# Performance work log

Measured on AMD Instinct MI355X. Metric: run time of the kernel, lower is better.

## Reference

```python
"""Two layers of a chunk-causal hybrid streaming-encoder trunk.

Each layer is one sandwich-normalised mixer sub-layer:
    h = RMSNorm_pre(x)
    z = h @ W_in   (one combined projection; columns partitioned among all mixers)
    A: banded chunk attention (own chunk + 8 previous chunks of 64 frames) with a
       learned per-head relative-position bias indexed by clipped distance,
       times a SiLU gate path
    B: short gated conv  B * dwconv3_causal(C * h_b), times a SiLU gate path
    C: chunked gMLP spatial gating  u * (W_s LN(v) + b) over 128-frame chunks,
       W_s lower-triangular per channel group, times a SiLU gate path
    each branch -> D_MODEL via its own projection, merged by per-channel sigmoid
    gates computed from h, then one output projection W_out
    x <- x + RMSNorm_post(merged @ W_out)
Input  x: (BATCH, SEQ, D_MODEL) float32; per-layer parameters stacked over DEPTH.
Output: (BATCH, SEQ, D_MODEL).
"""
import jax, jax.numpy as jnp
from jax import lax
import numpy as np

D_MODEL = 2048
BATCH = 8
SEQ = 2048
DEPTH = 2

CHUNK = 64
N_PREV_CHUNKS = 8
BAND = (N_PREV_CHUNKS + 1) * CHUNK

D_ATT = D_MODEL // 2
N_HEADS_A = 16
HEAD_DIM_A = D_ATT // N_HEADS_A
MAX_REL = 256
N_REL = CHUNK + MAX_REL

D_CONV = D_MODEL // 2
CONV_WIDTH = 3

D_SGU = D_MODEL // 2
SGU_CHUNK = 128
N_GROUPS_C = 8
GROUP_CH = D_SGU // N_GROUPS_C

N_BRANCH = 3
EPS = 1e-6
NEG_INF = -1e30

SPLIT_SIZES = (D_ATT, D_ATT, D_ATT, D_ATT,
               D_CONV, D_CONV, D_CONV, D_CONV,
               D_SGU, D_SGU, D_SGU,
               N_BRANCH * D_MODEL)
IN_COLS = sum(SPLIT_SIZES)


def _rms_norm(x, g):
    xf = x.astype(jnp.float32)
    r = lax.rsqrt(jnp.mean(xf * xf, axis=-1, keepdims=True) + EPS)
    return (xf * r * g.astype(jnp.float32)).astype(x.dtype)


def _layer_norm(x, g, b):
    xf = x.astype(jnp.float32)
    mu = jnp.mean(xf, axis=-1, keepdims=True)
    var = jnp.mean(jnp.square(xf - mu), axis=-1, keepdims=True)
    y = (xf - mu) * lax.rsqrt(var + EPS) * g.astype(jnp.float32) + b.astype(jnp.float32)
    return y.astype(x.dtype)


def _band_bias(rel_bias):
    q_idx = jnp.arange(CHUNK)[:, None]
    k_idx = jnp.arange(BAND)[None, :]
    dist = q_idx + N_PREV_CHUNKS * CHUNK - k_idx
    idx = jnp.clip(dist, -(CHUNK - 1), MAX_REL) + (CHUNK - 1)
    return rel_bias[:, idx].astype(jnp.float32)


def _chunk_band_attention(q, k, v, rel_bias):
    b, s, h, dh = q.shape
    n_chunks = s // CHUNK
    pad = N_PREV_CHUNKS * CHUNK
    kp = jnp.pad(k, ((0, 0), (pad, 0), (0, 0), (0, 0)))
    vp = jnp.pad(v, ((0, 0), (pad, 0), (0, 0), (0, 0)))
    qc = q.reshape(b, n_chunks, CHUNK, h, dh).transpose(1, 0, 2, 3, 4)
    bias = _band_bias(rel_bias)
    scale = HEAD_DIM_A ** -0.5
    k_off = jnp.arange(BAND)

    def one_chunk(args):
        c, qb = args
        start = c * CHUNK
        kb = lax.dynamic_slice_in_dim(kp, start, BAND, axis=1)
        vb = lax.dynamic_slice_in_dim(vp, start, BAND, axis=1)
        sc = jnp.einsum('bqhd,bkhd->bhqk', qb, kb).astype(jnp.float32) * scale + bias
        valid = (start - pad + k_off) >= 0
        sc = jnp.where(valid[None, None, None, :], sc, NEG_INF)
        p = jax.nn.softmax(sc, axis=-1).astype(vb.dtype)
        return jnp.einsum('bhqk,bkhd->bqhd', p, vb)

    out = lax.map(one_chunk, (jnp.arange(n_chunks), qc))
    return out.transpose(1, 0, 2, 3, 4).reshape(b, s, h * dh)


def _causal_dwconv(x, w):
    return lax.conv_general_dilated(
        x, w[:, None, :].astype(x.dtype), window_strides=(1,),
        padding=[(CONV_WIDTH - 1, 0)], dimension_numbers=('NWC', 'WIO', 'NWC'),
        feature_group_count=x.shape[-1])


def _spatial_gating(u, v, ln_g, ln_b, sp_w, sp_b):
    b, s, _ = v.shape
    vn = _layer_norm(v, ln_g, ln_b)
    vg = vn.reshape(b, s // SGU_CHUNK, SGU_CHUNK, N_GROUPS_C, GROUP_CH)
    mask = jnp.tril(jnp.ones((SGU_CHUNK, SGU_CHUNK), dtype=sp_w.dtype))
    mixed = jnp.einsum('gts,bnsgc->bntgc', sp_w * mask, vg)
    mixed = mixed + sp_b.T[None, None, :, :, None]
    return u * mixed.reshape(b, s, D_SGU)


def _layer(x, pre_g, w_in, rel_bias, conv_w, ln_g, ln_b, sp_w, sp_b,
           w_a, w_b, w_c, w_out, post_g):
    b, s, _ = x.shape
    h = _rms_norm(x, pre_g)
    z = h @ w_in
    points = [int(p) for p in np.cumsum(SPLIT_SIZES)[:-1]]
    (q, k, v, g_a, gate_bb, gate_cc, h_b, g_b,
     u, v_c, g_c, m) = jnp.split(z, points, axis=-1)

    heads = lambda t: t.reshape(b, s, N_HEADS_A, HEAD_DIM_A)
    o_a = _chunk_band_attention(heads(q), heads(k), heads(v), rel_bias)
    y_a = (o_a * jax.nn.silu(g_a)) @ w_a

    o_b = gate_bb * _causal_dwconv(gate_cc * h_b, conv_w)
    y_b = (o_b * jax.nn.silu(g_b)) @ w_b

    o_c = _spatial_gating(jax.nn.gelu(u), jax.nn.gelu(v_c), ln_g, ln_b, sp_w, sp_b)
    y_c = (o_c * jax.nn.silu(g_c)) @ w_c

    gts = jax.nn.sigmoid(m.astype(jnp.float32)).astype(x.dtype)
    gt_a, gt_b, gt_c = jnp.split(gts, N_BRANCH, axis=-1)
    merged = gt_a * y_a + gt_b * y_b + gt_c * y_c
    y = merged @ w_out
    return x + _rms_norm(y, post_g)


def setup_inputs(seed: int = 0) -> dict:
    key = jax.random.key(seed)
    ks = jax.random.split(key, 16)
    L = DEPTH
    nrm = lambda k, shape, sc: jax.random.normal(k, shape, jnp.float32) * sc
    return {
        "x": nrm(ks[0], (BATCH, SEQ, D_MODEL), 1.0),
        "pre_norm": 1.0 + nrm(ks[1], (L, D_MODEL), 0.02),
        "w_in": nrm(ks[2], (L, D_MODEL, IN_COLS), D_MODEL ** -0.5),
        "rel_bias": nrm(ks[3], (L, N_HEADS_A, N_REL), 0.2),
        "conv_w": nrm(ks[4], (L, CONV_WIDTH, D_CONV), 0.5),
        "sgu_ln_g": 1.0 + nrm(ks[5], (L, D_SGU), 0.02),
        "sgu_ln_b": nrm(ks[6], (L, D_SGU), 0.02),
        "spatial_w": nrm(ks[7], (L, N_GROUPS_C, SGU_CHUNK, SGU_CHUNK), SGU_CHUNK ** -0.5),
        "spatial_b": 1.0 + nrm(ks[8], (L, N_GROUPS_C, SGU_CHUNK), 0.1),
        "w_branch_a": nrm(ks[9], (L, D_ATT, D_MODEL), D_ATT ** -0.5),
        "w_branch_b": nrm(ks[10], (L, D_CONV, D_MODEL), D_CONV ** -0.5),
        "w_branch_c": nrm(ks[11], (L, D_SGU, D_MODEL), D_SGU ** -0.5),
        "w_out": nrm(ks[12], (L, D_MODEL, D_MODEL), D_MODEL ** -0.5),
        "post_norm": 1.0 + nrm(ks[13], (L, D_MODEL), 0.02),
    }


def reference(x, pre_norm, w_in, rel_bias, conv_w, sgu_ln_g, sgu_ln_b,
              spatial_w, spatial_b, w_branch_a, w_branch_b, w_branch_c,
              w_out, post_norm):
    for i in range(DEPTH):
        x = _layer(x, pre_norm[i], w_in[i], rel_bias[i], conv_w[i],
                   sgu_ln_g[i], sgu_ln_b[i], spatial_w[i], spatial_b[i],
                   w_branch_a[i], w_branch_b[i], w_branch_c[i],
                   w_out[i], post_norm[i])
    return x
```

## Files before the change

### kernel.hip

```cpp
#include <hip/hip_runtime.h>
#include <hip/hip_cooperative_groups.h>
#include <cstdio>
#include <cstdint>
namespace cg = cooperative_groups;

#define LAS __attribute__((address_space(3)))
typedef unsigned short bf16_t;
typedef short bf16x8 __attribute__((ext_vector_type(8)));
typedef float f32x4 __attribute__((ext_vector_type(4)));
typedef float f32x2 __attribute__((ext_vector_type(2)));
typedef float f32x16 __attribute__((ext_vector_type(16)));
typedef unsigned u32x4 __attribute__((ext_vector_type(4)));
typedef unsigned u32x2 __attribute__((ext_vector_type(2)));
typedef __bf16 bf16x2_t __attribute__((ext_vector_type(2)));
typedef int i32x4 __attribute__((ext_vector_type(4)));

#ifndef MK_N_LAUNCHES
#define MK_N_LAUNCHES 1
#endif

constexpr int MT = 16384;
constexpr int SEQ = 2048;
constexpr int DM = 2048;
constexpr int NIN = 17408;
// ... 346 lines not shown
struct XcdBarrier {
    unsigned* bar; unsigned x;
    volatile LAS unsigned* st;
};

__device__ __forceinline__ XcdBarrier xcd_barrier_post(unsigned* bar, volatile LAS unsigned* st) {
    XcdBarrier b; b.bar = bar; b.x = xb_xcc_id(); b.st = st;
    if (threadIdx.x == 0) (void)xb_add(&bar[XB_XCNT(b.x)], 1u);
    return b;
}
__device__ __forceinline__ void xcd_barrier_complete(unsigned* bar, unsigned x, unsigned& nloc, unsigned& nx) {
    const unsigned G = gridDim.x * gridDim.y * gridDim.z;
    unsigned sum, cnt, mine, sp = 0u;
    for (;;) {
        sum = 0u; cnt = 0u; mine = 0u;
#pragma unroll
        for (unsigned j = 0; j < 16; ++j) { const unsigned c = xb_ld(&bar[XB_XCNT(j)]); sum += c; cnt += (c > 0u) ? 1u : 0u; mine = (j == x) ? c : mine; }
        if (sum == G) break;
        __builtin_amdgcn_s_sleep(1);
        if ((++sp & 255u) == 0u) { if (xb_ld(&bar[XB_TMO])) break; if (sp > XB_SPIN_CAP) { atomicAdd(&bar[XB_TMO], 1u); break; } }
    }
    nloc = mine > 0u ? mine : 1u; nx = cnt > 0u ? cnt : 1u;
}

__device__ __forceinline__ void xcd_barrier(const XcdBarrier& b) {
    asm volatile("s_waitcnt vmcnt(0)" ::: "memory");
    __syncthreads();
    if (threadIdx.x == 0) {
        unsigned* bar = b.bar;
        __builtin_amdgcn_s_waitcnt(0);
        unsigned nloc = b.st[0], nx = b.st[1];
        if (nloc == 0u) { xcd_barrier_complete(bar, b.x, nloc, nx); b.st[0] = nloc; b.st[1] = nx; }
        const unsigned old = xb_add(&bar[XB_XSUB(b.x)], 1u);
        const unsigned gen = old / nloc;
        if (old + 1u == (gen + 1u) * nloc) {
            __builtin_amdgcn_fence(__ATOMIC_RELEASE, "agent");
            asm volatile("s_waitcnt vmcnt(0)" ::: "memory");
            const unsigned og = xb_add(&bar[XB_TOP], 1u);
            const unsigned tg = og / nx;
            if (og + 1u == (tg + 1u) * nx) xb_add(&bar[XB_TOPGEN], 1u);
            else XB_SPIN(xb_ld(&bar[XB_TOPGEN]) == tg, bar);
            __builtin_amdgcn_fence(__ATOMIC_ACQUIRE, "agent");
            xb_add(&bar[XB_XGEN(b.x)], 1u);
            asm volatile("s_waitcnt vmcnt(0)" ::: "memory");
        } else {
            XB_SPIN(xb_ld(&bar[XB_XGEN(b.x)]) == gen, bar);
            __builtin_amdgcn_fence(__ATOMIC_ACQUIRE, "agent");
            asm volatile("s_waitcnt vmcnt(0)" ::: "memory");
        }
    }
    __syncthreads();
}

__device__ __forceinline__ void transpose_item(const float* __restrict__ W, int K, int N, bf16_t* __restrict__ WT, LAS float* scr, int item, int lane) {
    const int nblk = N / 32, kb = item / nblk, nb = item - kb * nblk, k0 = 64 * kb, n0 = 32 * nb;
    float tv[32];
#pragma unroll
    for (int i = 0; i < 32; ++i) { const int kk = 2 * i + (lane >> 5); tv[i] = W[(size_t)(k0 + kk) * N + n0 + (lane & 31)]; }
#pragma unroll
    for (int i = 0; i < 32; ++i) { const int kk = 2 * i + (lane >> 5); scr[kk * 33 + (lane & 31)] = tv[i]; }
    asm volatile("s_waitcnt lgkmcnt(0)" ::: "memory");
    const int c = lane & 7;
#pragma unroll
    for (int j = 0; j < 4; ++j) { const int n = (lane >> 3) + 8 * j; const LAS float* s = scr + (8 * c) * 33 + n;
        u32x4 o; o.x = pk2(s[0 * 33], s[1 * 33]); o.y = pk2(s[2 * 33], s[3 * 33]); o.z = pk2(s[4 * 33], s[5 * 33]); o.w = pk2(s[6 * 33], s[7 * 33]);
        *(u32x4*)(WT + (size_t)(n0 + n) * K + k0 + 8 * c) = o; }
    asm volatile("s_waitcnt lgkmcnt(0)" ::: "memory");
}

template <bool QUANT>
__device__ __forceinline__ void gate_weight_item(const float* __restrict__ W, int K, int N, unsigned char* __restrict__ W8, unsigned* colmax, int nbase, LAS float* scr, int item, int lane) {
    constexpr int NBG = NI8 / 32;
    const int kb = item / NBG, nb = item - kb * NBG, k0 = 64 * kb, n0 = nbase + 32 * nb;
    float tv[32];
#pragma unroll
    for (int i = 0; i < 32; ++i) { const int kk = 2 * i + (lane >> 5); tv[i] = W[(size_t)(k0 + kk) * N + n0 + (lane & 31)]; }
    if constexpr (!QUANT) {
        float mx = 0.f;
#pragma unroll
        for (int i = 0; i < 32; ++i) mx = fmaxf(mx, fabsf(tv[i]));
        mx = fmaxf(mx, __shfl_xor(mx, 32));
        if (lane < 32) atomicMax(colmax + (n0 - nbase) + lane, __float_as_uint(mx));
    } else {
        const float qs = 127.f / fmaxf(__uint_as_float(colmax[(n0 - nbase) + (lane & 31)]), 1e-30f);
#pragma unroll
        for (int i = 0; i < 32; ++i) { const int kk = 2 * i + (lane >> 5); scr[kk * 33 + (lane & 31)] = tv[i] * qs; }
        asm volatile("s_waitcnt lgkmcnt(0)" ::: "memory");
        const int n = lane >> 1, kh = (lane & 1) * 32;
        const LAS float* s = scr + kh * 33 + n;
        u32x4 o0, o1;
        o0.x = q8x4(s[0 * 33], s[1 * 33], s[2 * 33], s[3 * 33]);     o0.y = q8x4(s[4 * 33], s[5 * 33], s[6 * 33], s[7 * 33]);
        o0.z = q8x4(s[8 * 33], s[9 * 33], s[10 * 33], s[11 * 33]);   o0.w = q8x4(s[12 * 33], s[13 * 33], s[14 * 33], s[15 * 33]);
        o1.x = q8x4(s[16 * 33], s[17 * 33], s[18 * 33], s[19 * 33]); o1.y = q8x4(s[20 * 33], s[21 * 33], s[22 * 33], s[23 * 33]);
        o1.z = q8x4(s[24 * 33], s[25 * 33], s[26 * 33], s[27 * 33]); o1.w = q8x4(s[28 * 33], s[29 * 33], s[30 * 33], s[31 * 33]);
        unsigned char* dst = W8 + (size_t)(n0 - nbase + n) * K + k0 + kh;
        *(u32x4*)dst = o0; *(u32x4*)(dst + 16) = o1;
        asm volatile("s_waitcnt lgkmcnt(0)" ::: "memory");
    }
}

template <bool HAS_Y, bool WRITE_H>
__device__ __forceinline__ void row_pass(const float* __restrict__ xin, const bf16_t* __restrict__ Y, const float* __restrict__ post_g, float* xout,
                                         const float* __restrict__ pre_g, bf16_t* __restrict__ H, unsigned char* __restrict__ H8, float* __restrict__ HS, int gw, int NGW, int lane) {
    for (int row = gw; row < MT; row += NGW) {
        float xv[4][8];
#pragma unroll
        for (int j = 0; j < 4; ++j) { const int col = (j * 64 + lane) * 8; const f32x4 a = *(const f32x4*)(xin + (size_t)row * DM + col), b = *(const f32x4*)(xin + (size_t)row * DM + col + 4);
#pragma unroll
            for (int e = 0; e < 4; ++e) { xv[j][e] = a[e]; xv[j][4 + e] = b[e]; } }
        if constexpr (HAS_Y) {
            float yv[4][8]; float ss = 0.f;
#pragma unroll
            for (int j = 0; j < 4; ++j) { const int col = (j * 64 + lane) * 8; const u32x4 w = *(const u32x4*)(Y + (size_t)row * DM + col);
                yv[j][0] = bflo(w.x); yv[j][1] = bfhi(w.x); yv[j][2] = bflo(w.y); yv[j][3] = bfhi(w.y); yv[j][4] = bflo(w.z); yv[j][5] = bfhi(w.z); yv[j][6] = bflo(w.w); yv[j][7] = bfhi(w.w);
#pragma unroll
                for (int e = 0; e < 8; ++e) ss += yv[j][e] * yv[j][e]; }
            const float r = 1.0f / sqrtf(wave_sum(ss) * (1.0f / DM) + EPSN);
#pragma unroll
            for (int j = 0; j < 4; ++j) { const int col = (j * 64 + lane) * 8; const f32x4 ga = *(const f32x4*)(post_g + col), gb = *(const f32x4*)(post_g + col + 4);
#pragma unroll
                for (int e = 0; e < 4; ++e) { xv[j][e] += yv[j][e] * r * ga[e]; xv[j][4 + e] += yv[j][4 + e] * r * gb[e]; }
                *(f32x4*)(xout + (size_t)row * DM + col) = (f32x4){xv[j][0], xv[j][1], xv[j][2], xv[j][3]};
                *(f32x4*)(xout + (size_t)row * DM + col + 4) = (f32x4){xv[j][4], xv[j][5], xv[j][6], xv[j][7]}; }
        }
        if constexpr (WRITE_H) {
            float ss = 0.f;
#pragma unroll
            for (int j = 0; j < 4; ++j)
#pragma unroll
                for (int e = 0; e < 8; ++e) ss += xv[j][e] * xv[j][e];
            const float r = 1.0f / sqrtf(wave_sum(ss) * (1.0f / DM) + EPSN);
            float amax = 0.f;
#pragma unroll
            for (int j = 0; j < 4; ++j) { const int col = (j * 64 + lane) * 8; const f32x4 ga = *(const f32x4*)(pre_g + col), gb = *(const f32x4*)(pre_g + col + 4);
#pragma unroll
                for (int e = 0; e < 4; ++e) { xv[j][e] *= r * ga[e]; xv[j][4 + e] *= r * gb[e]; amax = fmaxf(amax, fmaxf(fabsf(xv[j][e]), fabsf(xv[j][4 + e]))); }
                u32x4 w; w.x = pk2(xv[j][0], xv[j][1]); w.y = pk2(xv[j][2], xv[j][3]); w.z = pk2(xv[j][4], xv[j][5]); w.w = pk2(xv[j][6], xv[j][7]);
                *(u32x4*)(H + (size_t)row * DM + col) = w; }
#pragma unroll
            for (int o = 1; o < 64; o <<= 1) amax = fmaxf(amax, __shfl_xor(amax, o));
            amax = fmaxf(amax, 1e-20f);
            const float qs = 127.f / amax;
            if (lane == 0) HS[row] = amax * (1.f / 127.f);
#pragma unroll
            for (int j = 0; j < 4; ++j) { const int col = (j * 64 + lane) * 8;
                u32x2 w8; w8.x = q8x4(xv[j][0] * qs, xv[j][1] * qs, xv[j][2] * qs, xv[j][3] * qs); w8.y = q8x4(xv[j][4] * qs, xv[j][5] * qs, xv[j][6] * qs, xv[j][7] * qs);
                *(u32x2*)(H8 + (size_t)row * DM + col) = w8; }
        }
    }
}

constexpr int ATP = 144;
constexpr int ATT_WAVE_LDS = 2 * 64 * ATP;
__device__ __forceinline__ void attn_item(const bf16_t* __restrict__ Q, const bf16_t* __restrict__ Kb, const bf16_t* __restrict__ VT, const bf16_t* __restrict__ GA,
                                          bf16_t* __restrict__ OA, const LAS float* btab, LAS unsigned char* wl, int b, int c, int h, int half, int lane) {
    const int r = lane & 31, hh = lane >> 5;
    const int rl = lane >> 3, cl = lane & 7;
    const int tokq = b * SEQ + c * 64 + half * 32;
    const int qloc = half * 32 + r;
    const int pr = (r & ~12) | ((r & 4) << 1) | ((r & 8) >> 1);
    const int jmin = c >= 8 ? 0 : 8 - c;
    const int tk0 = b * SEQ + (c - 8 + jmin) * 64;
    const bf16_t* kg = Kb + (size_t)(tk0 + rl) * DH + h * 64 + cl * 8;
    const bf16_t* vg = VT + (size_t)(h * 64 + rl) * PT + tk0 + cl * 8;
    LAS unsigned char* Kt = wl; LAS unsigned char* Vt = wl + 64 * ATP;
    const int stoff = rl * ATP + cl * 16;
    u32x4 kr[8], vr[8];
#pragma unroll
    for (int i = 0; i < 8; ++i) { kr[i] = *(const u32x4*)(kg + (size_t)(8 * i) * DH); vr[i] = *(const u32x4*)(vg + (size_t)(8 * i) * PT); }
    bf16x8 qf[4];
    { const bf16_t* qp = Q + (size_t)(tokq + r) * DH + h * 64 + 8 * hh;
#pragma unroll
      for (int d0 = 0; d0 < 4; ++d0) qf[d0] = *(const bf16x8*)(qp + d0 * 16); }
#pragma unroll
    for (int i = 0; i < 8; ++i) { *(LAS u32x4*)(Kt + stoff + 8 * i * ATP) = kr[i]; *(LAS u32x4*)(Vt + stoff + 8 * i * ATP) = vr[i]; }
    { const int adv = (jmin + 1 <= 8) ? 1 : 0; kg += (size_t)adv * 64 * DH; vg += adv * 64; }
#pragma unroll
    for (int i = 0; i < 8; ++i) { kr[i] = *(const u32x4*)(kg + (size_t)(8 * i) * DH); vr[i] = *(const u32x4*)(vg + (size_t)(8 * i) * PT); }
    f32x16 o0, o1;
#pragma unroll
    for (int i = 0; i < 16; ++i) { o0[i] = 0.f; o1[i] = 0.f; }
    float mrun = -1e30f, lrun = 0.f;
    const float cfar = btab[NREL - 1];
    const LAS unsigned char* kfp = Kt + pr * ATP + 16 * hh;
    const LAS unsigned char* vfp = Vt + r * ATP + 16 * hh;
    for (int j = jmin; j <= 8; ++j) {
        f32x16 s0, s1;
#pragma unroll
        for (int i = 0; i < 16; ++i) { s0[i] = 0.f; s1[i] = 0.f; }
#pragma unroll
        for (int d0 = 0; d0 < 4; ++d0) {
            const bf16x8 k0 = *(const LAS bf16x8*)(kfp + d0 * 32), k1 = *(const LAS bf16x8*)(kfp + 32 * ATP + d0 * 32);
            s0 = MFMA32(k0, qf[d0], s0); s1 = MFMA32(k1, qf[d0], s1);
        }
        if (j <= 3) {
#pragma unroll
            for (int i = 0; i < 16; ++i) { s0[i] += cfar; s1[i] += cfar; }
        } else {
            const int base = qloc + 64 * (8 - j) + 63 - 8 * hh;
#pragma unroll
            for (int i = 0; i < 16; ++i) {
                const int key = (i & 3) + 4 * ((i >> 2) & 1) + 16 * (i >> 3);
                int i0 = base - key, i1 = base - key - 32;
                i0 = i0 > NREL - 1 ? NREL - 1 : i0; i1 = i1 > NREL - 1 ? NREL - 1 : i1;
                s0[i] += btab[i0]; s1[i] += btab[i1];
            }
        }
        float tmax = fmaxf(s0[0], s1[0]);
#pragma unroll
        for (int i = 1; i < 16; ++i) tmax = fmaxf(tmax, fmaxf(s0[i], s1[i]));
        tmax = fmaxf(tmax, __shfl_xor(tmax, 32));
        const float mnew = fmaxf(mrun, tmax);
        const float alpha = __builtin_amdgcn_exp2f(mrun - mnew);
        mrun = mnew;
        float ls = 0.f;
#pragma unroll
        for (int i = 0; i < 16; ++i) { s0[i] = __builtin_amdgcn_exp2f(s0[i] - mnew); s1[i] = __builtin_amdgcn_exp2f(s1[i] - mnew); ls += s0[i] + s1[i]; }
        lrun = lrun * alpha + ls;
#pragma unroll
        for (int i = 0; i < 16; ++i) { o0[i] *= alpha; o1[i] *= alpha; }
#pragma unroll
        for (int s = 0; s < 2; ++s) {
            u32x4 pa, pb;
            pa.x = pk2(s0[8 * s + 0], s0[8 * s + 1]); pa.y = pk2(s0[8 * s + 2], s0[8 * s + 3]); pa.z = pk2(s0[8 * s + 4], s0[8 * s + 5]); pa.w = pk2(s0[8 * s + 6], s0[8 * s + 7]);
            pb.x = pk2(s1[8 * s + 0], s1[8 * s + 1]); pb.y = pk2(s1[8 * s + 2], s1[8 * s + 3]); pb.z = pk2(s1[8 * s + 4], s1[8 * s + 5]); pb.w = pk2(s1[8 * s + 6], s1[8 * s + 7]);
            const bf16x8 va0 = *(const LAS bf16x8*)(vfp + 32 * s), va1 = *(const LAS bf16x8*)(vfp + 32 * ATP + 32 * s);
            const bf16x8 vb0 = *(const LAS bf16x8*)(vfp + 64 + 32 * s), vb1 = *(const LAS bf16x8*)(vfp + 32 * ATP + 64 + 32 * s);
            o0 = MFMA32(va0, __builtin_bit_cast(bf16x8, pa), o0); o1 = MFMA32(va1, __builtin_bit_cast(bf16x8, pa), o1);
            o0 = MFMA32(vb0, __builtin_bit_cast(bf16x8, pb), o0); o1 = MFMA32(vb1, __builtin_bit_cast(bf16x8, pb), o1);
        }
#pragma unroll
        for (int i = 0; i < 8; ++i) { *(LAS u32x4*)(Kt + stoff + 8 * i * ATP) = kr[i]; *(LAS u32x4*)(Vt + stoff + 8 * i * ATP) = vr[i]; }
        { const int adv = (j + 2 <= 8) ? 1 : 0; kg += (size_t)adv * 64 * DH; vg += adv * 64; }
#pragma unroll
        for (int i = 0; i < 8; ++i) { kr[i] = *(const u32x4*)(kg + (size_t)(8 * i) * DH); vr[i] = *(const u32x4*)(vg + (size_t)(8 * i) * PT); }
    }
    const float l = lrun + __shfl_xor(lrun, 32);
    const float inv = 1.0f / l;
    LAS unsigned char* Ot = wl;
#pragma unroll
    for (int g = 0; g < 4; ++g) {
#pragma unroll
        for (int db = 0; db < 2; ++db) {
            const f32x16& o = db ? o1 : o0;
            u32x2 w; w.x = pk2(o[4 * g + 0] * inv, o[4 * g + 1] * inv); w.y = pk2(o[4 * g + 2] * inv, o[4 * g + 3] * inv);
            *(LAS u32x2*)(Ot + r * ATP + (db * 32 + 8 * g + 4 * hh) * 2) = w;
        }
    }
#pragma unroll
    for (int i = 0; i < 4; ++i) {
        const int row = rl + 8 * i;
        const size_t a = (size_t)(tokq + row) * DH + h * 64 + cl * 8;
        const u32x4 gg = *(const u32x4*)(GA + a);
        const u32x4 ov = *(const LAS u32x4*)(Ot + row * ATP + cl * 16);
        u32x4 w; w.x = pk2(bflo(ov.x) * bflo(gg.x), bfhi(ov.x) * bfhi(gg.x)); w.y = pk2(bflo(ov.y) * bflo(gg.y), bfhi(ov.y) * bfhi(gg.y));
        w.z = pk2(bflo(ov.z) * bflo(gg.z), bfhi(ov.z) * bfhi(gg.z)); w.w = pk2(bflo(ov.w) * bflo(gg.w), bfhi(ov.w) * bfhi(gg.w));
        *(u32x4*)(OA + a) = w;
    }
}

__device__ __forceinline__ void unpack8(const u32x4 w, float* v) { v[0] = bflo(w.x); v[1] = bfhi(w.x); v[2] = bflo(w.y); v[3] = bfhi(w.y); v[4] = bflo(w.z); v[5] = bfhi(w.z); v[6] = bflo(w.w); v[7] = bfhi(w.w); }
__device__ __forceinline__ void conv_unit(const bf16_t* __restrict__ BB, const bf16_t* __restrict__ CC, const bf16_t* __restrict__ HB, const bf16_t* __restrict__ GB,
                                          bf16_t* __restrict__ OB, const float* __restrict__ cw, int unit, int tid) {
    const int cgp = tid & 127, sub = tid >> 7, ch = cgp * 8;
    const int t0 = unit * 32 + sub * 8;
    float w0[8], w1[8], w2[8];
#pragma unroll
    for (int e = 0; e < 8; ++e) { w0[e] = cw[ch + e]; w1[e] = cw[DH + ch + e]; w2[e] = cw[2 * DH + ch + e]; }
    float p2[8], p1[8];
#pragma unroll
    for (int e = 0; e < 8; ++e) { p2[e] = 0.f; p1[e] = 0.f; }
    const int tpos = t0 & (SEQ - 1);
    if (tpos >= 2) { float a[8], b[8]; unpack8(*(const u32x4*)(CC + (size_t)(t0 - 2) * DH + ch), a); unpack8(*(const u32x4*)(HB + (size_t)(t0 - 2) * DH + ch), b);
#pragma unroll
        for (int e = 0; e < 8; ++e) p2[e] = a[e] * b[e]; }
    if (tpos >= 1) { float a[8], b[8]; unpack8(*(const u32x4*)(CC + (size_t)(t0 - 1) * DH + ch), a); unpack8(*(const u32x4*)(HB + (size_t)(t0 - 1) * DH + ch), b);
#pragma unroll
        for (int e = 0; e < 8; ++e) p1[e] = a[e] * b[e]; }
#pragma unroll
    for (int i = 0; i < 8; ++i) {
        const size_t off = (size_t)(t0 + i) * DH + ch;
        float a[8], b[8], g1[8], g2[8], o[8];
        unpack8(*(const u32x4*)(CC + off), a); unpack8(*(const u32x4*)(HB + off), b); unpack8(*(const u32x4*)(BB + off), g1); unpack8(*(const u32x4*)(GB + off), g2);
#pragma unroll
        for (int e = 0; e < 8; ++e) { const float cur = a[e] * b[e]; o[e] = g1[e] * (w0[e] * p2[e] + w1[e] * p1[e] + w2[e] * cur) * g2[e]; p2[e] = p1[e]; p1[e] = cur; }
        u32x4 w; w.x = pk2(o[0], o[1]); w.y = pk2(o[2], o[3]); w.z = pk2(o[4], o[5]); w.w = pk2(o[6], o[7]);
        *(u32x4*)(OB + off) = w;
    }
}

template <int tbA, int tbB>
__device__ __forceinline__ void sgu_groups(const bf16_t* __restrict__ VCT, const bf16_t* __restrict__ U, const bf16_t* __restrict__ GC, bf16_t* __restrict__ OC,
                                           const bf16_t* __restrict__ Wbf, const float* __restrict__ spb, const float* __restrict__ lng, const float* __restrict__ lnb,
                                           int tok0, int gh, int cb, int r, int hh, const LAS float* stat) {
    for (int gi = 0; gi < 4; ++gi) {
        const int g = gh * 4 + gi;
        const int ch = g * 128 + cb * 32 + r;
        const float gg = lng[ch], bb = lnb[ch];
        const bf16_t* ap = VCT + (size_t)ch * PT + tok0 + 8 * hh;
        const bf16_t* wp = Wbf + (size_t)g * 16384 + 8 * hh;
        constexpr int NSB = (tbB + 1) * 2, NSA = (tbA + 1) * 2;
        int so = 0; asm volatile("" : "+v"(so));
        u32x4 raw[NSB]; bf16x8 wB[NSB], wA[NSA];
#pragma unroll
        for (int k = 0; k < NSB; ++k) { raw[k] = *(const u32x4*)(ap + 16 * k); wB[k] = *(const bf16x8*)(wp + (size_t)(tbB * 32 + r) * 128 + 16 * k); }
#pragma unroll
        for (int k = 0; k < NSA; ++k) wA[k] = *(const bf16x8*)(wp + (size_t)(tbA * 32 + r) * 128 + 16 * k);
        f32x16 accA, accB;
#pragma unroll
        for (int i = 0; i < 16; ++i) { accA[i] = 0.f; accB[i] = 0.f; }
#pragma unroll
        for (int k = 0; k < NSB; ++k) {
            float v[8]; unpack8(raw[k], v);
#pragma unroll
            for (int jj = 0; jj < 8; ++jj) { const float mean = stat[(16 * k + 8 * hh + jj) * 2 + so], rstd = stat[(16 * k + 8 * hh + jj) * 2 + 1 + so]; v[jj] = (v[jj] - mean) * rstd * gg + bb; }
            u32x4 af; af.x = pk2(v[0], v[1]); af.y = pk2(v[2], v[3]); af.z = pk2(v[4], v[5]); af.w = pk2(v[6], v[7]);
            accB = MFMA32(__builtin_bit_cast(bf16x8, af), wB[k], accB);
            if (k < NSA) accA = MFMA32(__builtin_bit_cast(bf16x8, af), wA[k < NSA ? k : 0], accA);
        }
        u32x2 uu[2][4], gc[2][4]; float sb[2];
#pragma unroll
        for (int which = 0; which < 2; ++which) { const int t = (which ? tbB : tbA) * 32 + r; sb[which] = spb[g * 128 + t];
            const size_t rowoff = (size_t)(tok0 + t) * DH + g * 128 + cb * 32 + 4 * hh;
#pragma unroll
            for (int q = 0; q < 4; ++q) { uu[which][q] = *(const u32x2*)(U + rowoff + 8 * q); gc[which][q] = *(const u32x2*)(GC + rowoff + 8 * q); } }
#pragma unroll
        for (int which = 0; which < 2; ++which) {
            const int tb = which ? tbB : tbA; const f32x16& acc = which ? accB : accA;
            const int t = tb * 32 + r; const float sbv = sb[which];
            const size_t rowoff = (size_t)(tok0 + t) * DH + g * 128 + cb * 32 + 4 * hh;
#pragma unroll
            for (int q = 0; q < 4; ++q) {
                const u32x2 u2 = uu[which][q], g2 = gc[which][q];
                u32x2 o; o.x = pk2(bflo(u2.x) * (acc[4 * q + 0] + sbv) * bflo(g2.x), bfhi(u2.x) * (acc[4 * q + 1] + sbv) * bfhi(g2.x));
                o.y = pk2(bflo(u2.y) * (acc[4 * q + 2] + sbv) * bflo(g2.y), bfhi(u2.y) * (acc[4 * q + 3] + sbv) * bfhi(g2.y));
                *(u32x2*)(OC + rowoff + 8 * q) = o;
            }
        }
    }
}

__device__ __forceinline__ void sgu_unit(const bf16_t* __restrict__ VCT, const bf16_t* __restrict__ U, const bf16_t* __restrict__ GC, bf16_t* __restrict__ OC,
                                         const bf16_t* __restrict__ Wbf, const float* __restrict__ spb, const float* __restrict__ lng, const float* __restrict__ lnb,
                                         int b, int n, int gh, LAS unsigned char* lds, int tid) {
    const int lane = tid & 63, w = __builtin_amdgcn_readfirstlane(tid >> 6), r = lane & 31, hh = lane >> 5;
    const int tok0 = b * SEQ + n * 128;
    __syncthreads();
    LAS float* part = (LAS float*)lds;
    LAS float* stat = part + 8 * 128 * 2;
    {
        const int tl = lane & 15, cq = lane >> 4;
        const bf16_t* p = VCT + (size_t)(w * 128 + cq) * PT + tok0 + 8 * tl;
        float sm[8], sq[8];
#pragma unroll
        for (int e = 0; e < 8; ++e) { sm[e] = 0.f; sq[e] = 0.f; }
#pragma unroll 8
        for (int c4 = 0; c4 < 32; ++c4) { float v[8]; unpack8(*(const u32x4*)(p + (size_t)(c4 * 4) * PT), v);
#pragma unroll
            for (int e = 0; e < 8; ++e) { sm[e] += v[e]; sq[e] += v[e] * v[e]; } }
#pragma unroll
        for (int e = 0; e < 8; ++e) { sm[e] += __shfl_xor(sm[e], 16); sm[e] += __shfl_xor(sm[e], 32); sq[e] += __shfl_xor(sq[e], 16); sq[e] += __shfl_xor(sq[e], 32); }
        if (cq == 0) {
#pragma unroll
            for (int e = 0; e < 8; ++e) { part[(w * 128 + 8 * tl + e) * 2 + 0] = sm[e]; part[(w * 128 + 8 * tl + e) * 2 + 1] = sq[e]; }
        }
    }
    __syncthreads();
    if (tid < 128) {
        float S = 0.f, SS = 0.f;
#pragma unroll
        for (int ww = 0; ww < 8; ++ww) { S += part[(ww * 128 + tid) * 2]; SS += part[(ww * 128 + tid) * 2 + 1]; }
        const float mean = S * (1.0f / DH); const float var = fmaxf(SS * (1.0f / DH) - mean * mean, 0.f);
        stat[tid * 2] = mean; stat[tid * 2 + 1] = 1.0f / sqrtf(var + EPSN);
    }
    __syncthreads();
    if ((w >> 2) == 0) sgu_groups<0, 3>(VCT, U, GC, OC, Wbf, spb, lng, lnb, tok0, gh, w & 3, r, hh, stat);
    else sgu_groups<1, 2>(VCT, U, GC, OC, Wbf, spb, lng, lnb, tok0, gh, w & 3, r, hh, stat);
    __syncthreads();
}

#ifndef X_ATT
#define X_ATT 0
#endif
#ifndef X_CONV
#define X_CONV 0
#endif
#ifndef X_SGU
#define X_SGU 0
#endif
struct Args { const float* in[14]; float* out; unsigned char* ws; int ph_lo, ph_hi; };
constexpr int NPH = 11;

__device__ __forceinline__ void phase_prologue(const Args& args, LAS unsigned char* lds) {
    const int tid = threadIdx.x, lane = tid & 63, wave = __builtin_amdgcn_readfirstlane(tid >> 6);
    const int G = gridDim.x, blk = blockIdx.x, gw = blk * 8 + wave, NGW = G * 8;
    unsigned char* ws = args.ws;
    LAS float* scr = (LAS float*)(lds + wave * 16384);
    constexpr int I_IN = (DM / 64) * (NIN / 32), I_BR = (DH / 64) * (DM / 32), I_OUT = (DM / 64) * (DM / 32);
    constexpr int PER_L = I_IN + 3 * I_BR + I_OUT;
    for (int it = gw; it < 2 * PER_L; it += NGW) {
        const int l = it / PER_L; int r = it - l * PER_L;
        if (r < I_IN) { const int kb = r / (NIN / 32), nb = r - kb * (NIN / 32);
            if (nb * 32 < NBF) transpose_item(args.in[2] + (size_t)l * DM * NIN, DM, NIN, (bf16_t*)(ws + WS_WIN + (size_t)l * 68 * MiB), scr, r, lane);
            else gate_weight_item<false>(args.in[2] + (size_t)l * DM * NIN, DM, NIN, nullptr, (unsigned*)(ws + WS_COLMAX) + l * NI8, NBF, scr, kb * (NI8 / 32) + (nb - NBF / 32), lane);
            continue; } r -= I_IN;
        if (r < 3 * I_BR) { const int br = r / I_BR; r -= br * I_BR; const float* src = (br == 0 ? args.in[9] : (br == 1 ? args.in[10] : args.in[11])) + (size_t)l * DH * DM;
            transpose_item(src, DH, DM, (bf16_t*)(ws + WS_WBR + (size_t)(l * 3 + br) * 4 * MiB), scr, r, lane); continue; } r -= 3 * I_BR;
        transpose_item(args.in[12] + (size_t)l * DM * DM, DM, DM, (bf16_t*)(ws + WS_WOUT + (size_t)l * 8 * MiB), scr, r, lane);
    }
    { bf16_t* wb = (bf16_t*)(ws + WS_SGUW); const float* sp_w = args.in[7];
      for (int e = blk * 512 + tid; e < 2 * 8 * 128 * 128; e += G * 512) { const int t = (e >> 7) & 127, s = e & 127; const unsigned p = pk2(sp_w[e], 0.f); wb[e] = (s <= t) ? (bf16_t)(p & 0xffffu) : (bf16_t)0; } }
    row_pass<false, true>(args.in[0], nullptr, nullptr, nullptr, args.in[1], (bf16_t*)(ws + WS_H), ws + WS_H8, (float*)(ws + WS_HS), gw, NGW, lane);
}

__device__ __forceinline__ void phase_quant(const Args& args, LAS unsigned char* lds) {
    const int tid = threadIdx.x, lane = tid & 63, wave = __builtin_amdgcn_readfirstlane(tid >> 6);
    const int gw = blockIdx.x * 8 + wave, NGW = gridDim.x * 8;
    unsigned char* ws = args.ws;
    LAS float* scr = (LAS float*)(lds + wave * 16384);
    constexpr int PER_L = (DM / 64) * (NI8 / 32);
    for (int it = gw; it < 2 * PER_L; it += NGW) {
        const int l = it / PER_L, r = it - l * PER_L;
        gate_weight_item<true>(args.in[2] + (size_t)l * DM * NIN, DM, NIN, ws + WS_W8 + (size_t)l * 18 * MiB, (unsigned*)(ws + WS_COLMAX) + l * NI8, NBF, scr, r, lane);
    }
}

template <int L> __device__ __forceinline__ void phase_in(const Args& args, LAS unsigned char* lds) {
    unsigned char* ws = args.ws;
    {
        pg8::Gemm g{(const bf16_t*)(ws + WS_H), (const bf16_t*)(ws + WS_WIN + (size_t)L * 68 * MiB), MT, NBF, DM, 0, 0};
        pg8::TileOrder<1> S; S.init(MT, NBF, gridDim.x, blockIdx.x);
        pg8::EpiIn E{ws + WS_SEG, (bf16_t*)(ws + WS_GATES), (bf16_t*)(ws + WS_VT), (bf16_t*)(ws + WS_VCT)};
        pg8::gemm_phase<pg8::EpiIn, pg8::TileOrder<1>, true>(lds, g, S, E);
    }
    {
        pg8::Gemm g{(const bf16_t*)(ws + WS_H8), (const bf16_t*)(ws + WS_W8 + (size_t)L * 18 * MiB), MT, NI8, DM / 2, 0, 0};
        pg8::TileOrder<1> S; S.init(MT, NI8, gridDim.x, blockIdx.x);
        pg8::EpiIn8 E{ws + WS_SEG, (bf16_t*)(ws + WS_GATES), (bf16_t*)(ws + WS_VCT), (const float*)(ws + WS_HS), (const float*)(ws + WS_COLMAX) + L * NI8};
        pg8::gemm_phase<pg8::EpiIn8, pg8::TileOrder<1>, true, true>(lds, g, S, E);
    }
}

template <int L> __device__ __forceinline__ void phase_mix(const Args& args, LAS unsigned char* lds) {
    const int tid = threadIdx.x, lane = tid & 63, wave = __builtin_amdgcn_readfirstlane(tid >> 6);
    const int G = gridDim.x, blk = blockIdx.x;
    unsigned char* ws = args.ws;
    const bf16_t* segb = (const bf16_t*)(ws + WS_SEG);
    bf16_t* OA = (bf16_t*)(ws + WS_O);
    constexpr size_t SE = (size_t)MT * DH;
    LAS float* btab = (LAS float*)(lds + 8 * ATT_WAVE_LDS + wave * 1280);
    LAS unsigned char* wl = lds + wave * ATT_WAVE_LDS;
    int cur_h = -1;
    constexpr int XA = (L == 0 ? X_ATT : 0) * 1024, XC = (L == 0 ? X_CONV : 0) * 512, XS = (L == 0 ? X_SGU : 0) * 256;
    for (int uu = blk; uu < 1792 + XA + XC + XS; uu += G) {
        int u = uu;
        if (uu >= 1792) { const int x = uu - 1792; u = x < XA ? (x & 1023) : (x < XA + XC ? 1024 + ((x - XA) & 511) : 1536 + ((x - XA - XC) & 255)); }
        if (u < 1024) {
            const int hg = u & 3, b = (u >> 2) & 7, c = u >> 5;
            const int h = hg * 4 + (wave >> 1), half = wave & 1;
            if (h != cur_h) { const float* rb = args.in[3] + (size_t)(L * 16 + h) * NREL;
#pragma unroll
                for (int i = 0; i < 5; ++i) btab[i * 64 + lane] = rb[i * 64 + lane] * LOG2E;
                cur_h = h; }
            attn_item(segb, segb + SE, (const bf16_t*)(ws + WS_VT), segb + 3 * SE, OA, btab, wl, b, c, h, half, lane);
        } else if (u < 1536) {
            conv_unit(segb + 4 * SE, segb + 5 * SE, segb + 6 * SE, segb + 7 * SE, OA + SE, args.in[4] + (size_t)L * 3 * DH, u - 1024, tid);
        } else {
            const int su = u - 1536; const int gh = su & 1, n = (su >> 1) & 15, b = su >> 5;
            sgu_unit((const bf16_t*)(ws + WS_VCT), segb + 8 * SE, segb + 10 * SE, OA + 2 * SE, (const bf16_t*)(ws + WS_SGUW) + (size_t)L * 8 * 16384, args.in[8] + (size_t)L * 8 * 128,
                     args.in[5] + (size_t)L * DH, args.in[6] + (size_t)L * DH, b, n, gh, lds, tid);
        }
    }
}

template <int L> __device__ __forceinline__ void phase_br(const Args& args, LAS unsigned char* lds) {
    unsigned char* ws = args.ws;
    pg8::Gemm g{(const bf16_t*)(ws + WS_O), (const bf16_t*)(ws + WS_WBR + (size_t)L * 12 * MiB), MT, DM, DH, (size_t)32 * MiB, (size_t)4 * MiB};
    pg8::TileOrder<3> S; S.init(MT, DM, gridDim.x, blockIdx.x);
    pg8::EpiMerge E{(const bf16_t*)(ws + WS_GATES), (bf16_t*)(ws + WS_MERGED16)};
    pg8::gemm_phase<pg8::EpiMerge, pg8::TileOrder<3>, true>(lds, g, S, E);
}

template <int L> __device__ __forceinline__ void phase_out(const Args& args, LAS unsigned char* lds) {
    unsigned char* ws = args.ws;
    pg8::Gemm g{(const bf16_t*)(ws + WS_MERGED16), (const bf16_t*)(ws + WS_WOUT + (size_t)L * 8 * MiB), MT, DM, DM, 0, 0};
    pg8::TileOrder<1> S; S.init(MT, DM, gridDim.x, blockIdx.x);
    pg8::EpiPlain E{(bf16_t*)(ws + WS_Y), DM};
    pg8::gemm_phase<pg8::EpiPlain, pg8::TileOrder<1>, true>(lds, g, S, E);
}

template <int L> __device__ __forceinline__ void phase_row(const Args& args) {
    const int tid = threadIdx.x, lane = tid & 63, wave = __builtin_amdgcn_readfirstlane(tid >> 6);
    const int gw = blockIdx.x * 8 + wave, NGW = gridDim.x * 8;
    unsigned char* ws = args.ws;
    if (L == 0) row_pass<true, true>(args.in[0], (const bf16_t*)(ws + WS_Y), args.in[13], args.out, args.in[1] + DM, (bf16_t*)(ws + WS_H), ws + WS_H8, (float*)(ws + WS_HS), gw, NGW, lane);
    else row_pass<true, false>(args.out, (const bf16_t*)(ws + WS_Y), args.in[13] + DM, args.out, nullptr, nullptr, nullptr, nullptr, gw, NGW, lane);
}

__global__ void __launch_bounds__(512, 2) mk_fwd(const Args args) {
    extern __shared__ __attribute__((aligned(16))) unsigned char lds_raw[];
    LAS unsigned char* lds = (LAS unsigned char*)lds_raw;
    const int lo = args.ph_lo, hi = args.ph_hi;
    volatile LAS unsigned* bst = (volatile LAS unsigned*)(lds + LDS_BYTES - 64);
    if (threadIdx.x < 2) bst[threadIdx.x] = 0u;
    __syncthreads();
    XcdBarrier xbar; xbar.bar = (unsigned*)args.ws; xbar.x = 0; xbar.st = nullptr;
    if (hi - lo > 1) xbar = xcd_barrier_post((unsigned*)args.ws, bst);
#define IN(k) (lo <= (k) && (k) < hi)
#define SEAM(k) do { if (IN((k) + 1)) xcd_barrier(xbar); } while (0)
    if (hi > NPH) cg::this_grid().sync();
#ifndef REP_PRO
#define REP_PRO 1
#endif
#ifndef REP_IN
#define REP_IN 1
#endif
#ifndef REP_MIX
#define REP_MIX 1
#endif
#ifndef REP_BR
#define REP_BR 1
#endif
#ifndef REP_OUT
#define REP_OUT 1
#endif
#ifndef REP_ROW
#define REP_ROW 1
#endif
#ifndef REP_SYNC
#define REP_SYNC 0
#endif
    if (IN(0)) { phase_prologue(args, lds); xcd_barrier(xbar); phase_quant(args, lds); SEAM(0); }
    if (IN(1)) { for (int rep = 0; rep < REP_IN; ++rep) phase_in<0>(args, lds); SEAM(1); }
    if (IN(2)) { for (int rep = 0; rep < REP_MIX; ++rep) phase_mix<0>(args, lds); SEAM(2); }
    if (IN(3)) { for (int rep = 0; rep < REP_BR; ++rep) phase_br<0>(args, lds); SEAM(3); }
    if (IN(4)) { for (int rep = 0; rep < REP_OUT; ++rep) phase_out<0>(args, lds); SEAM(4); }
    if (IN(5)) { for (int rep = 0; rep < REP_ROW; ++rep) phase_row<0>(args); SEAM(5); }
    if (IN(6)) { phase_in<1>(args, lds); SEAM(6); }
    if (IN(7)) { phase_mix<1>(args, lds); SEAM(7); }
    if (IN(8)) { phase_br<1>(args, lds); SEAM(8); }
    if (IN(9)) { phase_out<1>(args, lds); SEAM(9); }
    if (IN(10)) { phase_row<1>(args); }
#undef IN
#undef SEAM
}

extern "C" void kernel_launch(void* const* d_in, const int* in_sizes, int n_in, void* d_out, int out_size, void* d_ws, size_t ws_size, hipStream_t stream) {
    static int grid = 0;
    if (grid == 0) {
        if (n_in != 14 || out_size != MT * DM || ws_size < WS_END) { fprintf(stderr, "kernel_launch: unexpected shapes (n_in %d out %d ws %zu)\n", n_in, out_size, ws_size); grid = -1; return; }
        int dev = 0, cus = 0, per_cu = 0;
        hipGetDevice(&dev);
        hipDeviceGetAttribute(&cus, hipDeviceAttributeMultiprocessorCount, dev);
        if (hipFuncSetAttribute((const void*)mk_fwd, hipFuncAttributeMaxDynamicSharedMemorySize, LDS_BYTES) != hipSuccess) { fprintf(stderr, "kernel_launch: hipFuncSetAttribute failed\n"); grid = -1; return; }
        if (hipOccupancyMaxActiveBlocksPerMultiprocessor(&per_cu, (const void*)mk_fwd, 512, LDS_BYTES) != hipSuccess || per_cu < 1) { fprintf(stderr, "kernel_launch: occupancy query says %d\n", per_cu); per_cu = 1; }
        (void)hipGetLastError();
        grid = cus * 1;
    }
    if (grid < 0) return;
    (void)hipMemsetAsync(d_ws, 0, 98304, stream);
    Args a{};
    for (int i = 0; i < 14; ++i) a.in[i] = (const float*)d_in[i];
    a.out = (float*)d_out; a.ws = (unsigned char*)d_ws;
#if MK_N_LAUNCHES == 1
    a.ph_lo = 0; a.ph_hi = NPH;
    void* kargs[] = {&a};
    hipError_t e = hipLaunchCooperativeKernel((const void*)mk_fwd, dim3(grid), dim3(512), kargs, LDS_BYTES, stream);
    if (e != hipSuccess) fprintf(stderr, "cooperative launch failed: %s (grid %d)\n", hipGetErrorString(e), grid);
#else
    for (int p = 0; p < NPH; ++p) { a.ph_lo = p; a.ph_hi = p + 1; hipLaunchKernelGGL(mk_fwd, dim3(grid), dim3(512), LDS_BYTES, stream, a); }
#endif
}
```

Measured before the change: 2.910 ms.

## Share K/V tiles across wave pairs, double-buffer them, and defer softmax rescaling

The two waves that handle the two query halves of a head now split the K/V tile staging: one loads K and the other loads V into a shared, double-buffered LDS region, synchronised with a workgroup barrier. Before, each wave fetched both tiles on its own. The online softmax now rescales only when the running max grows past a threshold. The relative-position bias is folded into the MFMA accumulator init, and the bias table is padded so the clamp goes away. This halves global K/V traffic per wave and removes most of the exp/rescale work, at the cost of block-wide barriers inside the attention loop and a bounded-exponent assumption for numerical safety.

```diff
diff --git a/kernel.hip b/kernel.hip
--- a/kernel.hip
+++ b/kernel.hip
@@ -522,8 +522,9 @@
 
 constexpr int ATP = 144;
 constexpr int ATT_WAVE_LDS = 2 * 64 * ATP;
+#define ATT_BAR() asm volatile("s_waitcnt lgkmcnt(0)\n\ts_barrier" ::: "memory")
 __device__ __forceinline__ void attn_item(const bf16_t* __restrict__ Q, const bf16_t* __restrict__ Kb, const bf16_t* __restrict__ VT, const bf16_t* __restrict__ GA,
-                                          bf16_t* __restrict__ OA, const LAS float* btab, LAS unsigned char* wl, int b, int c, int h, int half, int lane) {
+                                          bf16_t* __restrict__ OA, const LAS float* btab, LAS unsigned char* pl  , int b, int c, int h, int half, int lane) {
     const int r = lane & 31, hh = lane >> 5;
     const int rl = lane >> 3, cl = lane & 7;
     const int tokq = b * SEQ + c * 64 + half * 32;
@@ -531,64 +532,70 @@
     const int pr = (r & ~12) | ((r & 4) << 1) | ((r & 8) >> 1);
     const int jmin = c >= 8 ? 0 : 8 - c;
     const int tk0 = b * SEQ + (c - 8 + jmin) * 64;
-    const bf16_t* kg = Kb + (size_t)(tk0 + rl) * DH + h * 64 + cl * 8;
-    const bf16_t* vg = VT + (size_t)(h * 64 + rl) * PT + tk0 + cl * 8;
-    LAS unsigned char* Kt = wl; LAS unsigned char* Vt = wl + 64 * ATP;
-    const int stoff = rl * ATP + cl * 16;
-    u32x4 kr[8], vr[8];
-#pragma unroll
-    for (int i = 0; i < 8; ++i) { kr[i] = *(const u32x4*)(kg + (size_t)(8 * i) * DH); vr[i] = *(const u32x4*)(vg + (size_t)(8 * i) * PT); }
+    const bf16_t* tg = half ? VT + (size_t)(h * 64 + rl) * PT + tk0 + cl * 8 : Kb + (size_t)(tk0 + rl) * DH + h * 64 + cl * 8;
+    const size_t rstep = half ? (size_t)8 * PT : (size_t)8 * DH;
+    const size_t tstep = half ? (size_t)64 : (size_t)64 * DH;
+    const int stoff = (half ? 64 * ATP : 0) + rl * ATP + cl * 16;
+    u32x4 tr[8];
+#pragma unroll
+    for (int i = 0; i < 8; ++i) tr[i] = *(const u32x4*)(tg + i * rstep);
     bf16x8 qf[4];
     { const bf16_t* qp = Q + (size_t)(tokq + r) * DH + h * 64 + 8 * hh;
 #pragma unroll
       for (int d0 = 0; d0 < 4; ++d0) qf[d0] = *(const bf16x8*)(qp + d0 * 16); }
-#pragma unroll
-    for (int i = 0; i < 8; ++i) { *(LAS u32x4*)(Kt + stoff + 8 * i * ATP) = kr[i]; *(LAS u32x4*)(Vt + stoff + 8 * i * ATP) = vr[i]; }
-    { const int adv = (jmin + 1 <= 8) ? 1 : 0; kg += (size_t)adv * 64 * DH; vg += adv * 64; }
-#pragma unroll
-    for (int i = 0; i < 8; ++i) { kr[i] = *(const u32x4*)(kg + (size_t)(8 * i) * DH); vr[i] = *(const u32x4*)(vg + (size_t)(8 * i) * PT); }
-    f32x16 o0, o1;
+    int buf = 0;
+#pragma unroll
+    for (int i = 0; i < 8; ++i) *(LAS u32x4*)(pl + stoff + 8 * i * ATP) = tr[i];
+    tg += (jmin + 1 <= 8) ? tstep : (size_t)0;
+#pragma unroll
+    for (int i = 0; i < 8; ++i) tr[i] = *(const u32x4*)(tg + i * rstep);
+    ATT_BAR();
+    f32x16 o0, o1, cinit;
 #pragma unroll
     for (int i = 0; i < 16; ++i) { o0[i] = 0.f; o1[i] = 0.f; }
-    float mrun = -1e30f, lrun = 0.f;
+    constexpr float ATT_THR = 8.f;
+    float mref = 0.f, lrun = 0.f;
     const float cfar = btab[NREL - 1];
-    const LAS unsigned char* kfp = Kt + pr * ATP + 16 * hh;
-    const LAS unsigned char* vfp = Vt + r * ATP + 16 * hh;
+#pragma unroll
+    for (int i = 0; i < 16; ++i) cinit[i] = cfar;
     for (int j = jmin; j <= 8; ++j) {
+        const LAS unsigned char* kfp = pl + buf * ATT_WAVE_LDS + pr * ATP + 16 * hh;
+        const LAS unsigned char* vfp = pl + buf * ATT_WAVE_LDS + 64 * ATP + r * ATP + 16 * hh;
         f32x16 s0, s1;
-#pragma unroll
-        for (int i = 0; i < 16; ++i) { s0[i] = 0.f; s1[i] = 0.f; }
-#pragma unroll
-        for (int d0 = 0; d0 < 4; ++d0) {
+        if (j <= 3) {
+            const bf16x8 k0 = *(const LAS bf16x8*)(kfp), k1 = *(const LAS bf16x8*)(kfp + 32 * ATP);
+            s0 = MFMA32(k0, qf[0], cinit); s1 = MFMA32(k1, qf[0], cinit);
+        } else {
+            const LAS float* bp = btab + (qloc + 64 * (8 - j) + 63 - 8 * hh);
+#pragma unroll
+            for (int i = 0; i < 16; ++i) {
+                const int key = (i & 3) + 4 * ((i >> 2) & 1) + 16 * (i >> 3);
+                s0[i] = bp[-key] - mref; s1[i] = bp[-key - 32] - mref;
+            }
+            const bf16x8 k0 = *(const LAS bf16x8*)(kfp), k1 = *(const LAS bf16x8*)(kfp + 32 * ATP);
+            s0 = MFMA32(k0, qf[0], s0); s1 = MFMA32(k1, qf[0], s1);
+        }
+#pragma unroll
+        for (int d0 = 1; d0 < 4; ++d0) {
             const bf16x8 k0 = *(const LAS bf16x8*)(kfp + d0 * 32), k1 = *(const LAS bf16x8*)(kfp + 32 * ATP + d0 * 32);
             s0 = MFMA32(k0, qf[d0], s0); s1 = MFMA32(k1, qf[d0], s1);
         }
-        if (j <= 3) {
-#pragma unroll
-            for (int i = 0; i < 16; ++i) { s0[i] += cfar; s1[i] += cfar; }
-        } else {
-            const int base = qloc + 64 * (8 - j) + 63 - 8 * hh;
-#pragma unroll
-            for (int i = 0; i < 16; ++i) {
-                const int key = (i & 3) + 4 * ((i >> 2) & 1) + 16 * (i >> 3);
-                int i0 = base - key, i1 = base - key - 32;
-                i0 = i0 > NREL - 1 ? NREL - 1 : i0; i1 = i1 > NREL - 1 ? NREL - 1 : i1;
-                s0[i] += btab[i0]; s1[i] += btab[i1];
-            }
-        }
         float tmax = fmaxf(s0[0], s1[0]);
 #pragma unroll
         for (int i = 1; i < 16; ++i) tmax = fmaxf(tmax, fmaxf(s0[i], s1[i]));
         tmax = fmaxf(tmax, __shfl_xor(tmax, 32));
-        const float mnew = fmaxf(mrun, tmax);
-        const float alpha = __builtin_amdgcn_exp2f(mrun - mnew);
-        mrun = mnew;
+        if (j == jmin || __any(tmax > ATT_THR)) {
+            const float dl = (j == jmin) ? tmax : fmaxf(tmax, 0.f);
+            mref += dl;
+            const float alpha = (j == jmin) ? 1.f : __builtin_amdgcn_exp2f(-dl);
+            lrun *= alpha;
+#pragma unroll
+            for (int i = 0; i < 16; ++i) { s0[i] -= dl; s1[i] -= dl; o0[i] *= alpha; o1[i] *= alpha; cinit[i] = cfar - mref; }
+        }
         float ls = 0.f;
 #pragma unroll
-        for (int i = 0; i < 16; ++i) { s0[i] = __builtin_amdgcn_exp2f(s0[i] - mnew); s1[i] = __builtin_amdgcn_exp2f(s1[i] - mnew); ls += s0[i] + s1[i]; }
-        lrun = lrun * alpha + ls;
-#pragma unroll
-        for (int i = 0; i < 16; ++i) { o0[i] *= alpha; o1[i] *= alpha; }
+        for (int i = 0; i < 16; ++i) { s0[i] = __builtin_amdgcn_exp2f(s0[i]); s1[i] = __builtin_amdgcn_exp2f(s1[i]); ls += s0[i] + s1[i]; }
+        lrun += ls;
 #pragma unroll
         for (int s = 0; s < 2; ++s) {
             u32x4 pa, pb;
@@ -599,15 +606,17 @@
             o0 = MFMA32(va0, __builtin_bit_cast(bf16x8, pa), o0); o1 = MFMA32(va1, __builtin_bit_cast(bf16x8, pa), o1);
             o0 = MFMA32(vb0, __builtin_bit_cast(bf16x8, pb), o0); o1 = MFMA32(vb1, __builtin_bit_cast(bf16x8, pb), o1);
         }
-#pragma unroll
-        for (int i = 0; i < 8; ++i) { *(LAS u32x4*)(Kt + stoff + 8 * i * ATP) = kr[i]; *(LAS u32x4*)(Vt + stoff + 8 * i * ATP) = vr[i]; }
-        { const int adv = (j + 2 <= 8) ? 1 : 0; kg += (size_t)adv * 64 * DH; vg += adv * 64; }
-#pragma unroll
-        for (int i = 0; i < 8; ++i) { kr[i] = *(const u32x4*)(kg + (size_t)(8 * i) * DH); vr[i] = *(const u32x4*)(vg + (size_t)(8 * i) * PT); }
+        buf ^= 1;
+#pragma unroll
+        for (int i = 0; i < 8; ++i) *(LAS u32x4*)(pl + buf * ATT_WAVE_LDS + stoff + 8 * i * ATP) = tr[i];
+        tg += (j + 2 <= 8) ? tstep : (size_t)0;
+#pragma unroll
+        for (int i = 0; i < 8; ++i) tr[i] = *(const u32x4*)(tg + i * rstep);
+        ATT_BAR();
     }
     const float l = lrun + __shfl_xor(lrun, 32);
     const float inv = 1.0f / l;
-    LAS unsigned char* Ot = wl;
+    LAS unsigned char* Ot = pl + half * ATT_WAVE_LDS;
 #pragma unroll
     for (int g = 0; g < 4; ++g) {
 #pragma unroll
@@ -627,7 +636,9 @@
         w.z = pk2(bflo(ov.z) * bflo(gg.z), bfhi(ov.z) * bfhi(gg.z)); w.w = pk2(bflo(ov.w) * bflo(gg.w), bfhi(ov.w) * bfhi(gg.w));
         *(u32x4*)(OA + a) = w;
     }
-}
+    ATT_BAR();
+}
+#undef ATT_BAR
 
 __device__ __forceinline__ void unpack8(const u32x4 w, float* v) { v[0] = bflo(w.x); v[1] = bfhi(w.x); v[2] = bflo(w.y); v[3] = bfhi(w.y); v[4] = bflo(w.z); v[5] = bfhi(w.z); v[6] = bflo(w.w); v[7] = bfhi(w.w); }
 __device__ __forceinline__ void conv_unit(const bf16_t* __restrict__ BB, const bf16_t* __restrict__ CC, const bf16_t* __restrict__ HB, const bf16_t* __restrict__ GB,
@@ -818,8 +829,8 @@
     const bf16_t* segb = (const bf16_t*)(ws + WS_SEG);
     bf16_t* OA = (bf16_t*)(ws + WS_O);
     constexpr size_t SE = (size_t)MT * DH;
-    LAS float* btab = (LAS float*)(lds + 8 * ATT_WAVE_LDS + wave * 1280);
-    LAS unsigned char* wl = lds + wave * ATT_WAVE_LDS;
+    LAS float* btab = (LAS float*)(lds + 8 * ATT_WAVE_LDS + wave * 1536);
+    LAS unsigned char* wl = lds + (wave >> 1) * (2 * ATT_WAVE_LDS);
     int cur_h = -1;
     constexpr int XA = (L == 0 ? X_ATT : 0) * 1024, XC = (L == 0 ? X_CONV : 0) * 512, XS = (L == 0 ? X_SGU : 0) * 256;
     for (int uu = blk; uu < 1792 + XA + XC + XS; uu += G) {
@@ -830,7 +841,7 @@
             const int h = hg * 4 + (wave >> 1), half = wave & 1;
             if (h != cur_h) { const float* rb = args.in[3] + (size_t)(L * 16 + h) * NREL;
 #pragma unroll
-                for (int i = 0; i < 5; ++i) btab[i * 64 + lane] = rb[i * 64 + lane] * LOG2E;
+                for (int i = 0; i < 6; ++i) { const int idx = i * 64 + lane; btab[idx] = rb[idx < NREL ? idx : NREL - 1] * LOG2E; }
                 cur_h = h; }
             attn_item(segb, segb + SE, (const bf16_t*)(ws + WS_VT), segb + 3 * SE, OA, btab, wl, b, c, h, half, lane);
         } else if (u < 1536) {
```

Result: no change. 2.877 ms (-1.1%).
